# Kernel optimization log

Hardware: AMD Instinct MI355X
Metric: run time of the kernel (lower is better)

Reference implementation:

```python
import math
import jax, jax.numpy as jnp
from jax import lax

D_MODEL = 1024
BATCH = 16
SEQ = 2048
DEPTH = 2

RWKV_HEADS = 8
RWKV_HEAD_DIM = 64
RWKV_WIDTH = RWKV_HEADS * RWKV_HEAD_DIM
RWKV_DECAY_RANK = 64
RWKV_ICLR_RANK = 64
RWKV_GATE_RANK = 128
RWKV_SHIFT_COLS = 3 * RWKV_WIDTH + RWKV_DECAY_RANK + RWKV_ICLR_RANK + RWKV_GATE_RANK
RWKV_LN_EPS = 64e-5
SSD_HEADS = 8
SSD_HEAD_DIM = 64
SSD_WIDTH = SSD_HEADS * SSD_HEAD_DIM
SSD_GROUPS = 2
SSD_STATE = 128
SSD_CONV = 4
SSD_CHUNK = 128
SSD_XBC = SSD_WIDTH + 2 * SSD_GROUPS * SSD_STATE
SSD_NORM_EPS = 1e-5
S5_GROUP = 16
S5_GROUPS = 32
S5_WIDTH = S5_GROUP * S5_GROUPS
S5_STATE = 64
N_BRANCHES = 3
FFN_HIDDEN = -(-8 * D_MODEL // (3 * 256)) * 256
NORM_EPS = 1e-6
IN_COLS = RWKV_SHIFT_COLS + SSD_WIDTH + SSD_XBC + SSD_HEADS + S5_WIDTH + N_BRANCHES * D_MODEL


def _rms_norm(x, g, eps=NORM_EPS):
    xf = x.astype(jnp.float32)
    y = xf * lax.rsqrt(jnp.mean(xf * xf, axis=-1, keepdims=True) + eps)
    return (y * g.astype(jnp.float32)).astype(x.dtype)


def _token_shift(p):
    return jnp.pad(p, ((0, 0), (1, 0), (0, 0)))[:, :-1]


def _rwkv7_mixer(p, mu, w0, w_up, a0, a_up, g_up, k_k, k_a, r_k, ln_g, ln_b):
    f32 = jnp.float32
    bsz, T, _ = p.shape
    H, N, W = RWKV_HEADS, RWKV_HEAD_DIM, RWKV_WIDTH
    p = p + (_token_shift(p) - p) * mu
    r, k, v, wd, ad, gd = jnp.split(
        p, [W, 2 * W, 3 * W, 3 * W + RWKV_DECAY_RANK, 3 * W + RWKV_DECAY_RANK + RWKV_ICLR_RANK], axis=-1)
    w_log = -jax.nn.softplus(-(w0 + jnp.tanh(wd) @ w_up).astype(f32)) - 0.5
    decay = jnp.exp(-jnp.exp(w_log))
    a = jax.nn.sigmoid((a0 + ad @ a_up).astype(f32))
    g = jax.nn.sigmoid(gd) @ g_up
    heads = lambda t: t.reshape(bsz, T, H, N)
    kk = heads(k * k_k).astype(f32)
    kk = kk / jnp.maximum(jnp.linalg.norm(kk, axis=-1, keepdims=True), 1e-12)
    k = k.astype(f32) * (1.0 + (a - 1.0) * k_a)
    rh, kh, vh, wh, ah = heads(r.astype(f32)), heads(k), heads(v.astype(f32)), heads(decay), heads(a)

    def step(S, inp):
        r_t, w_t, k_t, v_t, kk_t, a_t = inp
        sa = jnp.einsum('bhvk,bhk->bhv', S, -kk_t)
        S = (S * w_t[:, :, None, :] + sa[..., None] * (kk_t * a_t)[:, :, None, :]
             + v_t[..., None] * k_t[:, :, None, :])
        return S, jnp.einsum('bhvk,bhk->bhv', S, r_t)

    tm = lambda t: jnp.moveaxis(t, 1, 0)
    S0 = jnp.zeros((bsz, H, N, N), f32)
    _, o = lax.scan(step, S0, (tm(rh), tm(wh), tm(kh), tm(vh), tm(kk), tm(ah)))
    o = jnp.moveaxis(o, 0, 1)
    mean = jnp.mean(o, axis=-1, keepdims=True)
    var = jnp.var(o, axis=-1, keepdims=True)
    o = ((o - mean) * lax.rsqrt(var + RWKV_LN_EPS)).reshape(bsz, T, W) * ln_g + ln_b
    bonus = jnp.sum(rh * kh * r_k, axis=-1, keepdims=True) * vh
    o = o + bonus.reshape(bsz, T, W)
    return (o * g).astype(p.dtype)


def _segsum(x):
    L = x.shape[-1]
    cs = jnp.cumsum(x, axis=-1)
    diff = cs[..., :, None] - cs[..., None, :]
    mask = jnp.tril(jnp.ones((L, L), dtype=bool))
    return jnp.where(mask, diff, -jnp.inf)


def _ssd_chunked(x, dA, Bm, Cm):
    b, T, H, P = x.shape
    G, N = Bm.shape[2], Bm.shape[3]
    J, L = H // G, SSD_CHUNK
    nc = T // L
    xc = x.reshape(b, nc, L, G, J, P)
    Bc = Bm.reshape(b, nc, L, G, N)
    Cc = Cm.reshape(b, nc, L, G, N)
    A = dA.reshape(b, nc, L, G, J).transpose(0, 3, 4, 1, 2)
    A_cs = jnp.cumsum(A, axis=-1)
    Lmat = jnp.exp(_segsum(A))
    scores = jnp.einsum('bclgn,bcsgn->bgcls', Cc, Bc)
    y_diag = jnp.einsum('bgjcls,bcsgjp->bclgjp', scores[:, :, None] * Lmat, xc)
    decay_states = jnp.exp(A_cs[..., -1:] - A_cs)
    states = jnp.einsum('bclgn,bgjcl,bclgjp->bcgjpn', Bc, decay_states, xc)
    states = jnp.concatenate([jnp.zeros_like(states[:, :1]), states], axis=1)
    chunk_decay = jnp.exp(_segsum(jnp.pad(A_cs[..., -1], ((0, 0), (0, 0), (0, 0), (1, 0)))))
    states = jnp.einsum('bgjzc,bcgjpn->bzgjpn', chunk_decay, states)[:, :-1]
    y_off = jnp.einsum('bclgn,bcgjpn,bgjcl->bclgjp', Cc, states, jnp.exp(A_cs))
    return (y_diag + y_off).reshape(b, T, H, P)


def _mamba2_mixer(z, xbc, dt_raw, conv_w, conv_b, dt_bias, a_log, d_skip, norm_g):
    f32 = jnp.float32
    bsz, T, _ = z.shape
    xbc = lax.conv_general_dilated(
        xbc, conv_w[:, None, :], window_strides=(1,), padding=[(SSD_CONV - 1, 0)],
        dimension_numbers=('NWC', 'WIO', 'NWC'), feature_group_count=SSD_XBC) + conv_b
    xbc = jax.nn.silu(xbc)
    xs, Bm, Cm = jnp.split(xbc, [SSD_WIDTH, SSD_WIDTH + SSD_GROUPS * SSD_STATE], axis=-1)
    xs = xs.astype(f32).reshape(bsz, T, SSD_HEADS, SSD_HEAD_DIM)
    Bm = Bm.astype(f32).reshape(bsz, T, SSD_GROUPS, SSD_STATE)
    Cm = Cm.astype(f32).reshape(bsz, T, SSD_GROUPS, SSD_STATE)
    dt = jax.nn.softplus((dt_raw + dt_bias).astype(f32))
    A = -jnp.exp(a_log.astype(f32))
    y = _ssd_chunked(xs * dt[..., None], dt * A, Bm, Cm) + xs * d_skip.astype(f32)[:, None]
    y = y.reshape(bsz, T, SSD_WIDTH) * jax.nn.silu(z.astype(f32))
    yg = y.reshape(bsz, T, SSD_GROUPS, SSD_WIDTH // SSD_GROUPS)
    yg = yg * lax.rsqrt(jnp.mean(yg * yg, axis=-1, keepdims=True) + SSD_NORM_EPS)
    return (yg.reshape(bsz, T, SSD_WIDTH) * norm_g).astype(z.dtype)


def _complex_affine_combine(e1, e2):
    a1r, a1i, b1r, b1i = e1
    a2r, a2i, b2r, b2i = e2
    return (a2r * a1r - a2i * a1i, a2r * a1i + a2i * a1r,
            a2r * b1r - a2i * b1i + b2r, a2r * b1i + a2i * b1r + b2i)


def _s5_mixer(u, lam_re, lam_im, log_step, b_re, b_im, c_re, c_im, d_skip, glu_w, glu_b):
    f32 = jnp.float32
    bsz, T, _ = u.shape
    G, N = S5_GROUPS, S5_STATE
    uf = u.astype(f32)
    lr, li = lam_re.astype(f32), lam_im.astype(f32)
    step = jnp.exp(log_step.astype(f32))[:, None]
    mag = jnp.exp(lr * step)
    ab_re, ab_im = mag * jnp.cos(li * step), mag * jnp.sin(li * step)
    den = lr * lr + li * li
    coef_re = ((ab_re - 1.0) * lr + ab_im * li) / den
    coef_im = (ab_im * lr - (ab_re - 1.0) * li) / den
    br, bi = b_re.astype(f32), b_im.astype(f32)
    bb_re = coef_re[..., None] * br - coef_im[..., None] * bi
    bb_im = coef_re[..., None] * bi + coef_im[..., None] * br
    ug = uf.reshape(bsz, T, G, S5_GROUP)
    bu_re = jnp.einsum('btgi,gni->btgn', ug, bb_re)
    bu_im = jnp.einsum('btgi,gni->btgn', ug, bb_im)
    a_re = jnp.broadcast_to(ab_re, (1, T, G, N))
    a_im = jnp.broadcast_to(ab_im, (1, T, G, N))
    _, _, s_re, s_im = lax.associative_scan(_complex_affine_combine, (a_re, a_im, bu_re, bu_im), axis=1)
    y = (jnp.einsum('btgn,gon->btgo', s_re, c_re.astype(f32))
         - jnp.einsum('btgn,gon->btgo', s_im, c_im.astype(f32)))
    y = y.reshape(bsz, T, S5_WIDTH) + d_skip.astype(f32) * uf
    zg = jax.nn.gelu(y)
    out = zg * jax.nn.sigmoid(zg @ glu_w.astype(f32) + glu_b.astype(f32))
    return out.astype(u.dtype)


def setup_inputs(seed: int = 0) -> dict:
    key = jax.random.key(seed)
    f32 = jnp.float32
    L = DEPTH

    def nrm(i, shape, scale=1.0):
        return jax.random.normal(jax.random.fold_in(key, i), shape, f32) * scale

    def unif(i, shape, lo, hi):
        return jax.random.uniform(jax.random.fold_in(key, i), shape, f32, lo, hi)

    ssd_dt = jnp.exp(unif(17, (L, SSD_HEADS), math.log(1e-3), math.log(1e-1)))
    return {
        "x": nrm(0, (BATCH, SEQ, D_MODEL)),
        "norm_mix": 1.0 + nrm(1, (L, D_MODEL), 0.02),
        "w_in": nrm(2, (L, D_MODEL, IN_COLS), D_MODEL ** -0.5),
        "rwkv_mu": unif(3, (L, RWKV_SHIFT_COLS), 0.0, 1.0),
        "rwkv_w0": jnp.linspace(-6.0, -1.0, RWKV_WIDTH, dtype=f32) + nrm(4, (L, RWKV_WIDTH), 0.1),
        "rwkv_w_up": nrm(5, (L, RWKV_DECAY_RANK, RWKV_WIDTH), 0.1 * RWKV_DECAY_RANK ** -0.5),
        "rwkv_a0": nrm(6, (L, RWKV_WIDTH), 0.1),
        "rwkv_a_up": nrm(7, (L, RWKV_ICLR_RANK, RWKV_WIDTH), 0.1 * RWKV_ICLR_RANK ** -0.5),
        "rwkv_g_up": nrm(8, (L, RWKV_GATE_RANK, RWKV_WIDTH), RWKV_GATE_RANK ** -0.5),
        "rwkv_k_k": 0.85 + nrm(9, (L, RWKV_WIDTH), 0.05),
        "rwkv_k_a": 1.0 + nrm(10, (L, RWKV_WIDTH), 0.05),
        "rwkv_r_k": nrm(11, (L, RWKV_HEADS, RWKV_HEAD_DIM), 0.1),
        "rwkv_ln_g": 1.0 + nrm(12, (L, RWKV_WIDTH), 0.02),
        "rwkv_ln_b": nrm(13, (L, RWKV_WIDTH), 0.02),
        "proj_a": nrm(14, (L, RWKV_WIDTH, D_MODEL), RWKV_WIDTH ** -0.5),
        "ssd_conv_w": nrm(15, (L, SSD_CONV, SSD_XBC), SSD_CONV ** -0.5),
        "ssd_conv_b": nrm(16, (L, SSD_XBC), 0.02),
        "ssd_dt_bias": ssd_dt + jnp.log(-jnp.expm1(-ssd_dt)),
        "ssd_a_log": jnp.log(unif(18, (L, SSD_HEADS), 1.0, 16.0)),
        "ssd_d": 1.0 + nrm(19, (L, SSD_HEADS), 0.02),
        "ssd_norm_g": 1.0 + nrm(20, (L, SSD_WIDTH), 0.02),
        "proj_b": nrm(21, (L, SSD_WIDTH, D_MODEL), SSD_WIDTH ** -0.5),
        "s5_lam_re": -0.5 + nrm(22, (L, S5_GROUPS, S5_STATE), 0.01),
        "s5_lam_im": math.pi * jnp.arange(S5_STATE, dtype=f32) + nrm(23, (L, S5_GROUPS, S5_STATE), 0.01),
        "s5_log_step": unif(24, (L, S5_GROUPS), math.log(1e-3), math.log(1e-1)),
        "s5_b_re": nrm(25, (L, S5_GROUPS, S5_STATE, S5_GROUP), (2.0 * S5_GROUP) ** -0.5),
        "s5_b_im": nrm(26, (L, S5_GROUPS, S5_STATE, S5_GROUP), (2.0 * S5_GROUP) ** -0.5),
        "s5_c_re": nrm(27, (L, S5_GROUPS, S5_GROUP, S5_STATE), S5_STATE ** -0.5),
        "s5_c_im": nrm(28, (L, S5_GROUPS, S5_GROUP, S5_STATE), S5_STATE ** -0.5),
        "s5_d": nrm(29, (L, S5_WIDTH)),
        "s5_glu_w": nrm(30, (L, S5_WIDTH, S5_WIDTH), S5_WIDTH ** -0.5),
        "s5_glu_b": nrm(31, (L, S5_WIDTH), 0.02),
        "proj_c": nrm(32, (L, S5_WIDTH, D_MODEL), S5_WIDTH ** -0.5),
        "w_out": nrm(33, (L, D_MODEL, D_MODEL), D_MODEL ** -0.5),
        "norm_ffn": 1.0 + nrm(34, (L, D_MODEL), 0.02),
# ... rest of the reference not shown
```

## Files before the change

kernel.hip:

```cpp
#include <hip/hip_runtime.h>
#include <hip/hip_cooperative_groups.h>
#include <cstdio>
#include <cstdint>
namespace cg = cooperative_groups;

namespace pg8 {
#define PG8_LAS __attribute__((address_space(3)))
typedef unsigned short bf16_t;
typedef short bf16x8 __attribute__((ext_vector_type(8)));
typedef float f32x4 __attribute__((ext_vector_type(4)));
typedef unsigned u32x4 __attribute__((ext_vector_type(4)));
constexpr int BM = 256, BK = 64, HALF = 128, HTB = HALF * BK * 2  , STAGE_BYTES = 8 * HTB, NXCD = 8, WGM = 4;

__host__ __device__ __forceinline__ int lds_byte(int r, int c) { const int st = (r >> 4) * 2 + (c >> 5), rr = r & 15, cc = c & 31, ob = rr * 64 + cc * 2; return st * 1024 + (ob ^ (((ob >> 9) & 1) << 5)); }
__host__ __device__ __forceinline__ void stage_rc(int b, int& R, int& C) { const int st = b / 1024, sb = b % 1024, swz = sb ^ (((sb >> 9) & 1) << 5); R = (st >> 1) * 16 + swz / 64; C = (st & 1) * 32 + (swz % 64) / 2; }
__host__ __device__ __forceinline__ int perm32(int rho) { const int n = rho >> 4, i = rho & 15; return 8 * (i >> 2) + 4 * n + (i & 3); }

struct Unit { int pm, pn; };
struct Gemm { const bf16_t* A; const bf16_t* Bt; int M, N, K; };

struct StaticOrder {
    int nM, nN, nwg, G, c;
    __host__ __device__ void init(int M, int N, int G_, int c_) { nM = M / BM; nN = N / BM; nwg = nM * nN; G = G_; c = c_; }
    __host__ __device__ bool next(int i, Unit& u) const {
// ... 398 lines not shown
        const float pr = AR[(15 - j) * 64 + n], pi = AI[(15 - j) * 64 + n];
        float v[2];
#pragma unroll
        for (int qq = 0; qq < 2; ++qq) { const float br = BBR[n * 16 + i + qq], bi = BBI[n * 16 + i + qq]; v[qq] = ri == 0 ? pr * br - pi * bi : pr * bi + pi * br; }
        *(unsigned*)(TM + (size_t)(256 + rr) * 256 + kk) = pk2(v[0], v[1]); }
    for (int e = tid; e < 64 * 64; e += NTHR) { const int nn = 64 * q + (e >> 6), n = e & 63, t = nn >> 4, o = nn & 15;
        const float cr = CR[o * 64 + n], ci = CI[o * 64 + n], pr = AR[(t + 1) * 64 + n], pi = AI[(t + 1) * 64 + n];
        *(unsigned*)(M3 + (size_t)nn * 128 + 2 * n) = pk2(cr * pr - ci * pi, -(cr * pi + ci * pr)); }
    __syncthreads();
}

template <bool WITH_DT, bool IN_BF> __device__ __forceinline__ void rmsnorm_rows(const void* X, const float* gamma, bf16_t* H, float* DT, const LAS float* wdt, int gw, int NGW, int lane) {
    lane = opq(lane);
    f32x4 g[4];
#pragma unroll
    for (int j = 0; j < 4; ++j) g[j] = *(const f32x4*)(gamma + 4 * lane + 256 * j);
    for (int m = gw; m < MTOK; m += 4 * NGW) {
        f32x4 v[4][4]; float s[4];
#pragma unroll
        for (int r = 0; r < 4; ++r) { const size_t xo = (size_t)(m + r * NGW) * DM + 4 * lane; s[r] = 0.f;
#pragma unroll
            for (int j = 0; j < 4; ++j) {
                if (IN_BF) { const u32x2 w = *(const u32x2*)((const bf16_t*)X + xo + 256 * j); v[r][j] = (f32x4){bf_lo(w.x), bf_hi(w.x), bf_lo(w.y), bf_hi(w.y)}; }
                else v[r][j] = *(const f32x4*)((const float*)X + xo + 256 * j);
                s[r] += (v[r][j].x * v[r][j].x + v[r][j].y * v[r][j].y) + (v[r][j].z * v[r][j].z + v[r][j].w * v[r][j].w); } }
#pragma unroll
        for (int r = 0; r < 4; ++r) {
            const float rinv = 1.f / sqrtf(wave_sum(s[r]) * (1.f / DM) + 1e-6f);
            bf16_t* hr = H + (size_t)(m + r * NGW) * DM + 4 * lane;
#pragma unroll
            for (int j = 0; j < 4; ++j) { v[r][j] = v[r][j] * rinv * g[j]; u32x2 o; o.x = pk2(v[r][j].x, v[r][j].y); o.y = pk2(v[r][j].z, v[r][j].w); *(u32x2*)(hr + 256 * j) = o; }
            if (WITH_DT) {
                float d[8];
#pragma unroll
                for (int q = 0; q < 8; ++q) { d[q] = 0.f;
#pragma unroll
                    for (int j = 0; j < 4; ++j) { const f32x4 w = *(const LAS f32x4*)(wdt + q * 1024 + 4 * lane + 256 * j); d[q] += (v[r][j].x * w.x + v[r][j].y * w.y) + (v[r][j].z * w.z + v[r][j].w * w.w); } }
#pragma unroll
                for (int q = 0; q < 8; ++q) d[q] = wave_sum(d[q]);
                if (lane == 0) { *(f32x4*)(DT + (size_t)(m + r * NGW) * 8) = (f32x4){d[0], d[1], d[2], d[3]}; *(f32x4*)(DT + (size_t)(m + r * NGW) * 8 + 4) = (f32x4){d[4], d[5], d[6], d[7]}; }
            }
        }
    }
}

__device__ __forceinline__ void phase_prep(KArgs ap_, int l, const void* X, LAS unsigned char* lds, int tid, int lane, int wave) {
    KArgs ap = ap_; asm volatile("" : "+s"(ap)); KArgsRef a = *ap; tid = opq(tid); lane = opq(lane);
    unsigned char* ws = a.ws;
    if ((int)blockIdx.x < 128) s5_prep(ap, l, blockIdx.x >> 2, blockIdx.x & 3, lds, tid);
    LAS float* scr = (LAS float*)(lds + wave * 8448);
    const int gw = blockIdx.x * NWAVES + wave, NGW = gridDim.x * NWAVES;
    const float* w_in = a.in[2] + (size_t)l * DM * IN_COLS;
    constexpr int I_WIN = 16 * 120, I_WG = 16 * 96, I_P = 8 * 32, I_GLU = 8 * 16, I_WOUT = 16 * 32, I_FIN = 16 * 176, I_FOUT = 44 * 32, I_UP = 16, I_GUP = 32;
    constexpr int NITEMS = I_WIN + I_WG + 3 * I_P + I_GLU + I_WOUT + I_FIN + I_FOUT + 2 * I_UP + I_GUP;
    const int NGWT = 3 * 128 * NWAVES;
    const int gwt = (int)blockIdx.x >= 128 ? ((int)blockIdx.x - 128) * NWAVES + wave : 2 * 128 * NWAVES + (int)blockIdx.x * NWAVES + wave;
    const int nslot = (int)blockIdx.x >= 128 ? 2 : 1;
    for (int sl = 0; sl < nslot; ++sl)
    for (int it = gwt + sl * 128 * NWAVES; it < NITEMS; it += NGWT) {
        int r = it;
        if (r < I_WIN) { const int kb = r / 120, nb = r % 120, n0 = 32 * nb, c0 = n0 < 3328 ? n0 : n0 + 8; tr_item(w_in, IN_COLS, 64 * kb, c0, (bf16_t*)(ws + WS_WIN), 1024, n0, scr, lane); continue; } r -= I_WIN;
        if (r < I_WG) { const int kb = r / 96, nb = r % 96, n0 = 32 * nb; tr_item(w_in, IN_COLS, 64 * kb, 3848 + n0, (bf16_t*)(ws + WS_WG), 1024, n0, scr, lane); continue; } r -= I_WG;
        if (r < I_P) { tr_item(a.in[14] + (size_t)l * 512 * 1024, 1024, 64 * (r / 32), 32 * (r % 32), (bf16_t*)(ws + WS_PA), 512, 32 * (r % 32), scr, lane); continue; } r -= I_P;
        if (r < I_P) { tr_item(a.in[21] + (size_t)l * 512 * 1024, 1024, 64 * (r / 32), 32 * (r % 32), (bf16_t*)(ws + WS_PB), 512, 32 * (r % 32), scr, lane); continue; } r -= I_P;
        if (r < I_P) { tr_item(a.in[32] + (size_t)l * 512 * 1024, 1024, 64 * (r / 32), 32 * (r % 32), (bf16_t*)(ws + WS_PC), 512, 32 * (r % 32), scr, lane); continue; } r -= I_P;
        if (r < I_GLU) { tr_item(a.in[30] + (size_t)l * 512 * 512, 512, 64 * (r / 16), 32 * (r % 16), (bf16_t*)(ws + WS_GLU), 512, 32 * (r % 16), scr, lane); continue; } r -= I_GLU;
        if (r < I_WOUT) { tr_item(a.in[33] + (size_t)l * 1024 * 1024, 1024, 64 * (r / 32), 32 * (r % 32), (bf16_t*)(ws + WS_WOUT), 1024, 32 * (r % 32), scr, lane); continue; } r -= I_WOUT;
        if (r < I_FIN) { const int kb = r / 176, nb = r % 176, c0 = ((nb >> 2) & 1) * FFH + 128 * (nb >> 3) + 32 * (nb & 3);
            tr_item(a.in[35] + (size_t)l * 1024 * 2 * FFH, 2 * FFH, 64 * kb, c0, (bf16_t*)(ws + WS_FIN), 1024, 32 * nb, scr, lane); continue; } r -= I_FIN;
        if (r < I_FOUT) { tr_item(a.in[36] + (size_t)l * FFH * 1024, 1024, 64 * (r / 32), 32 * (r % 32), (bf16_t*)(ws + WS_FOUT), FFH, 32 * (r % 32), scr, lane); continue; } r -= I_FOUT;
        if (r < I_UP) { tr_item(a.in[5] + (size_t)l * 64 * 512, 512, 0, 32 * r, (bf16_t*)(ws + WS_WUP), 64, 32 * r, scr, lane); continue; } r -= I_UP;
        if (r < I_UP) { tr_item(a.in[7] + (size_t)l * 64 * 512, 512, 0, 32 * r, (bf16_t*)(ws + WS_AUP), 64, 32 * r, scr, lane); continue; } r -= I_UP;
        tr_item(a.in[8] + (size_t)l * 128 * 512, 512, 64 * (r / 16), 32 * (r % 16), (bf16_t*)(ws + WS_GUP), 128, 32 * (r % 16), scr, lane);
    }
    __syncthreads();
    LAS float* wdt = (LAS float*)lds;
    for (int e = tid; e < 8192; e += NTHR) { const int k = e >> 3, q = e & 7; wdt[q * 1024 + k] = w_in[(size_t)k * IN_COLS + 3328 + q]; }
    __syncthreads();
    if (l == 0) rmsnorm_rows<true, false>(X, a.in[1] + l * DM, (bf16_t*)(ws + WS_H), (float*)(ws + WS_DT), wdt, gw, NGW, lane);
    else rmsnorm_rows<true, true>(X, a.in[1] + l * DM, (bf16_t*)(ws + WS_H), (float*)(ws + WS_DT), wdt, gw, NGW, lane);
    __syncthreads();
}

constexpr int R_CT = 16, R_NCH = SEQ / R_CT;
constexpr int R_BW = 0, R_BA = 9216, R_BG = 18432, R_AW = 35840, R_AA = 38144, R_AG = 40448, R_VEC2 = 44800, R_VEC3 = 85760, R_BON = 110336, R_INV = 111104, R_OB = 111168;
struct StepV { f32x4 n0, n1, w0, w1, b0, b1, k0, k1, r0, r1; f32x2 vv; };
__device__ __forceinline__ StepV rw_load(const LAS float* v2, const LAS float* vvb, int t, int jj, int rp) {
    StepV s; const LAS float* p = v2 + t * 64 + 8 * jj;
    s.n0 = *(const LAS f32x4*)(p); s.n1 = *(const LAS f32x4*)(p + 4);
    s.w0 = *(const LAS f32x4*)(p + 1024); s.w1 = *(const LAS f32x4*)(p + 1028);
    s.b0 = *(const LAS f32x4*)(p + 2048); s.b1 = *(const LAS f32x4*)(p + 2052);
    s.k0 = *(const LAS f32x4*)(p + 3072); s.k1 = *(const LAS f32x4*)(p + 3076);
    s.r0 = *(const LAS f32x4*)(p + 4096); s.r1 = *(const LAS f32x4*)(p + 4100);
    s.vv = *(const LAS f32x2*)(vvb + t * 64 + 2 * rp);
    return s;
}
template <int CTRL> __device__ __forceinline__ float dppb(float x) { return __builtin_bit_cast(float, __builtin_amdgcn_update_dpp(0, __builtin_bit_cast(int, x), CTRL, 0xf, 0xf, true)); }
__device__ __forceinline__ float red8b(float x) { x += dppb<0xB1>(x); x += dppb<0x4E>(x); x += dppb<0x141>(x); return x; }
__device__ __forceinline__ void rw_step(f32x2 (&S)[8], const StepV& s, LAS float* ob, int t, int jj, int rp) {
    const f32x2 nA[4] = {{s.n0.x, s.n0.y}, {s.n0.z, s.n0.w}, {s.n1.x, s.n1.y}, {s.n1.z, s.n1.w}};
    const f32x2 wA[4] = {{s.w0.x, s.w0.y}, {s.w0.z, s.w0.w}, {s.w1.x, s.w1.y}, {s.w1.z, s.w1.w}};
    const f32x2 bA[4] = {{s.b0.x, s.b0.y}, {s.b0.z, s.b0.w}, {s.b1.x, s.b1.y}, {s.b1.z, s.b1.w}};
    const f32x2 kA[4] = {{s.k0.x, s.k0.y}, {s.k0.z, s.k0.w}, {s.k1.x, s.k1.y}, {s.k1.z, s.k1.w}};
    const f32x2 rA[4] = {{s.r0.x, s.r0.y}, {s.r0.z, s.r0.w}, {s.r1.x, s.r1.y}, {s.r1.z, s.r1.w}};
    f32x2 a0 = S[0] * nA[0], a1 = S[4] * nA[0];
#pragma unroll
    for (int i = 1; i < 4; ++i) { a0 += S[i] * nA[i]; a1 += S[4 + i] * nA[i]; }
    float sa0 = red8b(a0.x + a0.y), sa1 = red8b(a1.x + a1.y);
    const float v0 = s.vv.x, v1 = s.vv.y;
#pragma unroll
    for (int i = 0; i < 4; ++i) { S[i] = S[i] * wA[i] + (bA[i] * sa0 + kA[i] * v0); S[4 + i] = S[4 + i] * wA[i] + (bA[i] * sa1 + kA[i] * v1); }
    f32x2 o0 = S[0] * rA[0], o1 = S[4] * rA[0];
#pragma unroll
    for (int i = 1; i < 4; ++i) { o0 += S[i] * rA[i]; o1 += S[4 + i] * rA[i]; }
    f32x2 o; o.x = red8b(o0.x + o0.y); o.y = red8b(o1.x + o1.y);
    if (jj == 0) *(LAS f32x2*)(ob + t * 64 + 2 * rp) = o;
}
__device__ __forceinline__ void rwkv_unit(KArgs ap_, int l, int b, int h, LAS unsigned char* lds, int tid, int lane, int wave) {
    KArgs ap = ap_; asm volatile("" : "+s"(ap)); KArgsRef a = *ap; tid = opq(tid); lane = opq(lane);
    unsigned char* ws = a.ws;
    const bf16_t* proj = (const bf16_t*)(ws + WS_PROJ);
    bf16_t* Ya = (bf16_t*)(ws + WS_YA);
    LAS bf16_t* BW = (LAS bf16_t*)(lds + R_BW); LAS bf16_t* BA = (LAS bf16_t*)(lds + R_BA); LAS bf16_t* BG = (LAS bf16_t*)(lds + R_BG);
    LAS bf16_t* AW = (LAS bf16_t*)(lds + R_AW); LAS bf16_t* AA = (LAS bf16_t*)(lds + R_AA); LAS bf16_t* AG = (LAS bf16_t*)(lds + R_AG);
    LAS float* VEC2 = (LAS float*)(lds + R_VEC2);
    LAS float* VEC3 = (LAS float*)(lds + R_VEC3);
    LAS float* BONP = (LAS float*)(lds + R_BON);
    LAS float* INV = (LAS float*)(lds + R_INV);
    LAS float* OBB = (LAS float*)(lds + R_OB);
    const float* mu = a.in[3] + l * 1792;
    const float* w0 = a.in[4] + l * 512 + 64 * h; const float* a0 = a.in[6] + l * 512 + 64 * h;
    const float* k_k = a.in[9] + l * 512 + 64 * h; const float* k_a = a.in[10] + l * 512 + 64 * h; const float* r_k = a.in[11] + l * 512 + 64 * h;
    const float* ln_g = a.in[12] + l * 512 + 64 * h; const float* ln_b = a.in[13] + l * 512 + 64 * h;
    { const bf16_t* wup = (const bf16_t*)(ws + WS_WUP) + (size_t)64 * h * 64; const bf16_t* aup = (const bf16_t*)(ws + WS_AUP) + (size_t)64 * h * 64; const bf16_t* gup = (const bf16_t*)(ws + WS_GUP) + (size_t)64 * h * 128;
      { const int n = tid >> 3, c = tid & 7; *(LAS u32x4*)(BW + n * 72 + 8 * c) = *(const u32x4*)(wup + n * 64 + 8 * c); *(LAS u32x4*)(BA + n * 72 + 8 * c) = *(const u32x4*)(aup + n * 64 + 8 * c); }
      for (int e = tid; e < 1024; e += NTHR) { const int n = e >> 4, c = e & 15; *(LAS u32x4*)(BG + n * 136 + 8 * c) = *(const u32x4*)(gup + n * 128 + 8 * c); } }
    const bool is_scan = wave < 4;
    const size_t rowbase = (size_t)b * SEQ;
    f32x2 S[8];
#pragma unroll
    for (int i = 0; i < 8; ++i) S[i] = (f32x2){0.f, 0.f};
    const int rp = (tid >> 3) & 31, jj = tid & 7;
    const int pt = tid & 255, pw = wave & 3;
    u32x4 RC[4], RP[4];
#pragma unroll
    for (int i = 0; i < 4; ++i) { RC[i] = (u32x4){0u, 0u, 0u, 0u}; RP[i] = (u32x4){0u, 0u, 0u, 0u}; }
    __syncthreads();

#define RW_LD(IDX, KIND, tok, colv, lcv, MU, DSTF, DSTB, LDB) do { \
    const int t_ = (cn_) * R_CT + (tok); const bf16_t* pr_ = proj + (rowbase + t_) * NPROJ + (colv); \
    RC[IDX] = *(const u32x4*)pr_; RP[IDX] = t_ > 0 ? *(const u32x4*)(pr_ - NPROJ) : (u32x4){0u, 0u, 0u, 0u}; } while (0)
#define RW_PAIR(IDX, KIND, tok, colv, lcv, MU, DSTF, DSTB, LDB) do { \
    float cur_[8], prv_[8], v_[8]; unpack8(RC[IDX], cur_); unpack8(RP[IDX], prv_); \
    { const f32x4 m0_ = *(const f32x4*)(mu + (colv)), m1_ = *(const f32x4*)(mu + (colv) + 4); \
      _Pragma("unroll") for (int e = 0; e < 4; ++e) { v_[e] = cur_[e] + (prv_[e] - cur_[e]) * m0_[e]; v_[4 + e] = cur_[4 + e] + (prv_[4 + e] - cur_[4 + e]) * m1_[e]; } } \
    if (KIND <= 2) { LAS float* d_ = (DSTF) + (tok) * 64 + (lcv); *(LAS f32x4*)d_ = (f32x4){v_[0], v_[1], v_[2], v_[3]}; *(LAS f32x4*)(d_ + 4) = (f32x4){v_[4], v_[5], v_[6], v_[7]}; \
        if (KIND == 1) { const f32x4 k0_ = *(const f32x4*)(k_k + (lcv)), k1_ = *(const f32x4*)(k_k + (lcv) + 4); float q_ = 0.f; _Pragma("unroll") for (int e = 0; e < 4; ++e) { const float x_ = v_[e] * k0_[e], y_ = v_[4 + e] * k1_[e]; q_ += x_ * x_ + y_ * y_; } q_ = red8b(q_); if (((lcv) >> 3) == 0) INV[tok] = __builtin_amdgcn_rsqf(fmaxf(q_, 1e-24f)); } } \
    else { if (KIND == 3) { _Pragma("unroll") for (int e = 0; e < 8; ++e) v_[e] = ftanh(v_[e]); } \
        if (KIND == 5) { _Pragma("unroll") for (int e = 0; e < 8; ++e) v_[e] = sigm(v_[e]); } \
        *(LAS u32x4*)((DSTB) + (tok) * (LDB) + (lcv)) = pack8(v_); } } while (0)
#define RW_FORPAIRS(OP) do { const int ln = opq(lane); \
    if (pw == 0) { _Pragma("unroll") for (int i = 0; i < 2; ++i) { const int tok = (ln >> 3) + 8 * i, lc = 8 * (ln & 7); \
            OP(2 * i, 3, tok, P_WD + lc, lc, muA, v2, AW, 72); OP(2 * i + 1, 4, tok, P_AD + lc, lc, muB, v2, AA, 72); } } \
    else if (pw == 1) { _Pragma("unroll") for (int i = 0; i < 2; ++i) { const int tok = (ln >> 4) + 4 * i, lc = 8 * (ln & 15), tok2 = (ln >> 3) + 8 * i, lc2 = 8 * (ln & 7); \
            OP(2 * i, 5, tok, P_GD + lc, lc, muA, v2, AG, 136); OP(2 * i + 1, 0, tok2, P_R + 64 * h + lc2, lc2, muB, v2 + 4096, AW, 72); } } \
    else if (pw == 2) { _Pragma("unroll") for (int i = 0; i < 2; ++i) { const int tok = 8 + (ln >> 4) + 4 * i, lc = 8 * (ln & 15), tok2 = (ln >> 3) + 8 * i, lc2 = 8 * (ln & 7); \
            OP(2 * i, 5, tok, P_GD + lc, lc, muA, v2, AG, 136); OP(2 * i + 1, 2, tok2, P_V + 64 * h + lc2, lc2, muB, v3, AW, 72); } } \
    else { _Pragma("unroll") for (int i = 0; i < 2; ++i) { const int tok = (ln >> 3) + 8 * i, lc = 8 * (ln & 7); \
            OP(i, 1, tok, P_K + 64 * h + lc, lc, muA, v2 + 3072, AW, 72); } } \
    } while (0)
#define RW_LOAD(cn) do { const int cn_ = (cn); LAS float* v2 = nullptr; LAS float* v3 = nullptr; (void)v2; (void)v3; RW_FORPAIRS(RW_LD); } while (0)
#define RW_PREP1(cn) do { const int cn_ = (cn); (void)cn_; \
    LAS float* v2 = VEC2 + (cn_ & 1) * 5120; LAS float* v3 = VEC3 + (cn_ % 3) * 2048; RW_FORPAIRS(RW_PAIR); } while (0)

#define RW_PREP2(cn) do { const int ln2 = opq(lane); const int r16 = ln2 & 15, q4 = ln2 >> 4, kq = 8 * q4, nn = 16 * pw + r16; \
    const float w0n = w0[nn], a0n = a0[nn], kkn = k_k[nn], kan = k_a[nn], rkn = r_k[nn]; \
    LAS float* v2 = VEC2 + ((cn) & 1) * 5120; LAS float* v3 = VEC3 + ((cn) % 3) * 2048; LAS float* bp = BONP + ((cn) % 3) * 64; \
    const f32x4 z4_ = {0.f, 0.f, 0.f, 0.f}; \
    f32x4 cw = MFMA16(ldsfrag(AW, r16, 72, kq), ldsfrag(BW, 16 * pw + r16, 72, kq), z4_); cw = MFMA16(ldsfrag(AW, r16, 72, 32 + kq), ldsfrag(BW, 16 * pw + r16, 72, 32 + kq), cw); \
    f32x4 ca = MFMA16(ldsfrag(AA, r16, 72, kq), ldsfrag(BA, 16 * pw + r16, 72, kq), z4_); ca = MFMA16(ldsfrag(AA, r16, 72, 32 + kq), ldsfrag(BA, 16 * pw + r16, 72, 32 + kq), ca); \
    f32x4 cgt = MFMA16(ldsfrag(AG, r16, 136, kq), ldsfrag(BG, 16 * pw + r16, 136, kq), z4_); \
    _Pragma("unroll") for (int ks = 1; ks < 4; ++ks) cgt = MFMA16(ldsfrag(AG, r16, 136, 32 * ks + kq), ldsfrag(BG, 16 * pw + r16, 136, 32 * ks + kq), cgt); \
    _Pragma("unroll") for (int j = 0; j < 4; ++j) { const int tok = 4 * q4 + j; \
        const float wv = __expf(-0.6065306597f * sigm(w0n + cw[j])); const float av = sigm(a0n + ca[j]); \
        const float kr = v2[3072 + tok * 64 + nn], rr = v2[4096 + tok * 64 + nn], inv = INV[tok]; \
        const float kk = kr * kkn * inv, kp = kr * (1.f + (av - 1.f) * kan); \
        v2[tok * 64 + nn] = -kk; v2[1024 + tok * 64 + nn] = wv; v2[2048 + tok * 64 + nn] = kk * av; v2[3072 + tok * 64 + nn] = kp; \
        v3[1024 + tok * 64 + nn] = cgt[j]; \
        float bs = rr * kp * rkn; bs = red16(bs); if (r16 == 0) bp[tok * 4 + pw] = bs; } \
    } while (0)

#define RW_FIN(cf) do { \
    const LAS float* ob = OBB + ((cf) & 1) * 1024; const LAS float* v3 = VEC3 + ((cf) % 3) * 2048; const LAS float* bp = BONP + ((cf) % 3) * 64; \
    const int pt_ = opq(pt); const int tok = pt_ >> 4, sub = pt_ & 15, n0 = 4 * sub; \
    const f32x4 o = *(const LAS f32x4*)(ob + tok * 64 + n0); \
    float s = (o.x + o.y) + (o.z + o.w); s = red16(s); \
    const float mean = s * (1.f / 64.f); const f32x4 d = o - mean; \
    float q = (d.x * d.x + d.y * d.y) + (d.z * d.z + d.w * d.w); q = red16(q); \
    const float rstd = __builtin_amdgcn_rsqf(q * (1.f / 64.f) + 64e-5f); \
    const f32x4 lg = *(const f32x4*)(ln_g + n0), lb = *(const f32x4*)(ln_b + n0); \
    const f32x4 vv = *(const LAS f32x4*)(v3 + tok * 64 + n0), gg = *(const LAS f32x4*)(v3 + 1024 + tok * 64 + n0); \
    const f32x4 bq = *(const LAS f32x4*)(bp + tok * 4); const float bon = (bq.x + bq.y) + (bq.z + bq.w); \
    const f32x4 y = (d * rstd * lg + lb + vv * bon) * gg; \
    u32x2 w; w.x = pk2(y.x, y.y); w.y = pk2(y.z, y.w); \
    *(u32x2*)(Ya + (rowbase + (cf) * R_CT + tok) * 512 + 64 * h + n0) = w; } while (0)

#define RW_SCAN8(c, t0) do { \
    const int a2_ = opq(R_VEC2 + ((c) & 1) * 20480 + 32 * jj), a3_ = opq(R_VEC3 + ((c) % 3) * 8192 + 8 * rp), ao_ = opq(R_OB + ((c) & 1) * 4096 + 8 * rp); \
    const LAS float* v2 = (const LAS float*)(lds + a2_); const LAS float* vvb = (const LAS float*)(lds + a3_); LAS float* ob = (LAS float*)(lds + ao_); \
    StepV cur = rw_load(v2, vvb, (t0), 0, 0); \
    _Pragma("unroll") for (int i = 0; i < 8; ++i) { StepV nxt; if (i < 7) nxt = rw_load(v2, vvb, (t0) + i + 1, 0, 0); \
        rw_step(S, cur, ob, (t0) + i, jj, 0); if (i < 7) cur = nxt; } } while (0)

    if (!is_scan) { RW_LOAD(0); RW_PREP1(0); RW_LOAD(1); }
    __syncthreads();
    if (!is_scan) RW_PREP2(0);
    __syncthreads();
#pragma unroll 1
    for (int c = 0; c < R_NCH; ++c) {
        if (is_scan) { RW_SCAN8(c, 0); } else { if (c + 1 < R_NCH) RW_PREP1(c + 1); if (c + 2 < R_NCH) RW_LOAD(c + 2); }
        __syncthreads();
        if (is_scan) { RW_SCAN8(c, 8); } else { if (c + 1 < R_NCH) RW_PREP2(c + 1); if (c >= 1) RW_FIN(c - 1); }
        __syncthreads();
    }
    if (!is_scan) RW_FIN(R_NCH - 1);
    __syncthreads();
#undef RW_PREP1
#undef RW_LOAD
#undef RW_LD
#undef RW_PAIR
#undef RW_FORPAIRS
#undef RW_PREP2
#undef RW_FIN
#undef RW_SCAN8
}

constexpr int S_LD = 136;
constexpr int S_CS = 0, S_BS = 34816, S_BT = 69632, S_XT = 104448, S_SB = 121856, S_ACS = 139264, S_DTV = 139776;
__device__ __forceinline__ void ssd_unit(KArgs ap_, int l, int b, int h, LAS unsigned char* lds, int tid, int lane, int wave) {
    KArgs ap = ap_; asm volatile("" : "+s"(ap)); KArgsRef a = *ap; tid = opq(tid); lane = opq(lane);
    unsigned char* ws = a.ws;
    const bf16_t* proj = (const bf16_t*)(ws + WS_PROJ);
    const float* dtraw = (const float*)(ws + WS_DT);
    bf16_t* Yb = (bf16_t*)(ws + WS_YB);
    LAS bf16_t* Cs = (LAS bf16_t*)(lds + S_CS); LAS bf16_t* Bs = (LAS bf16_t*)(lds + S_BS); LAS bf16_t* BT = (LAS bf16_t*)(lds + S_BT);
    LAS bf16_t* XT = (LAS bf16_t*)(lds + S_XT); LAS bf16_t* SB = (LAS bf16_t*)(lds + S_SB);
    LAS float* ACS = (LAS float*)(lds + S_ACS); LAS float* DTV = (LAS float*)(lds + S_DTV);
    const int g = h >> 2;
    const float* cw = a.in[15] + (size_t)l * 4 * 1024; const float* cb = a.in[16] + l * 1024;
    const float dtb = a.in[17][l * 8 + h], Ah = -expf(a.in[18][l * 8 + h]), Dh = a.in[19][l * 8 + h];
    const size_t rowbase = (size_t)b * SEQ;
    const int r16 = lane & 15, q4 = lane >> 4, kq = 8 * q4;
    f32x4 st[4];
#pragma unroll
    for (int i = 0; i < 4; ++i) st[i] = (f32x4){0.f, 0.f, 0.f, 0.f};
    for (int e = tid; e < 64 * S_LD / 2; e += NTHR) ((LAS unsigned*)SB)[e] = 0u;
    __syncthreads();
    for (int t0 = 0; t0 < SEQ; t0 += 128) {
        if (tid < 128) DTV[tid] = softplusf(dtraw[(rowbase + t0 + tid) * 8 + h] + dtb);
        __syncthreads();
        if (wave == 0) { const float a0 = DTV[2 * lane] * Ah, a1 = DTV[2 * lane + 1] * Ah; float s = a0 + a1;
#pragma unroll
            for (int o = 1; o < 64; o <<= 1) { const float t = __shfl_up(s, o); if (lane >= o) s += t; }
            ACS[2 * lane + 1] = s; ACS[2 * lane] = s - a1; }
        __syncthreads();
        const float acsL = ACS[127];
        for (int item = tid; item < 640; item += NTHR) {
            const int tg = item / 40, vec = item % 40, l0 = 8 * tg;
            int col, kind, lc;
            if (vec < 8) { kind = 0; lc = 8 * vec; col = P_XS + 64 * h + lc; }
            else if (vec < 24) { kind = 1; lc = 8 * (vec - 8); col = P_B + 128 * g + lc; }
            else { kind = 2; lc = 8 * (vec - 24); col = P_C + 128 * g + lc; }
            const int cc = col - P_XS;
            u32x4 in[11];
#pragma unroll
            for (int i = 0; i < 11; ++i) { const int t = t0 + l0 - 3 + i; in[i] = t >= 0 ? *(const u32x4*)(proj + (rowbase + t) * NPROJ + col) : (u32x4){0u, 0u, 0u, 0u}; }
            float wj[4][8], bias[8];
#pragma unroll
            for (int j = 0; j < 4; ++j) { const f32x4 x0 = *(const f32x4*)(cw + j * 1024 + cc), x1 = *(const f32x4*)(cw + j * 1024 + cc + 4);
                wj[j][0] = x0.x; wj[j][1] = x0.y; wj[j][2] = x0.z; wj[j][3] = x0.w; wj[j][4] = x1.x; wj[j][5] = x1.y; wj[j][6] = x1.z; wj[j][7] = x1.w; }
            { const f32x4 x0 = *(const f32x4*)(cb + cc), x1 = *(const f32x4*)(cb + cc + 4); bias[0] = x0.x; bias[1] = x0.y; bias[2] = x0.z; bias[3] = x0.w; bias[4] = x1.x; bias[5] = x1.y; bias[6] = x1.z; bias[7] = x1.w; }
            float out[8][8];
#pragma unroll
            for (int tt = 0; tt < 8; ++tt)
#pragma unroll
                for (int e = 0; e < 8; ++e) out[tt][e] = bias[e];
#pragma unroll
            for (int i = 0; i < 11; ++i) { float x[8]; unpack8(in[i], x);
#pragma unroll
                for (int j = 0; j < 4; ++j) { const int tt = i - j;
                    if (tt >= 0 && tt < 8) {
#pragma unroll
                        for (int e = 0; e < 8; ++e) out[tt][e] += wj[j][e] * x[e]; } } }
#pragma unroll
            for (int tt = 0; tt < 8; ++tt)
#pragma unroll
                for (int e = 0; e < 8; ++e) out[tt][e] = out[tt][e] * sigm(out[tt][e]);
            if (kind == 0) {
                float dtl[8];
#pragma unroll
                for (int tt = 0; tt < 8; ++tt) dtl[tt] = DTV[l0 + tt];
#pragma unroll
                for (int e = 0; e < 8; ++e) { float c[8];
#pragma unroll
                    for (int tt = 0; tt < 8; ++tt) c[tt] = out[tt][e] * dtl[tt];
                    *(LAS u32x4*)(XT + (lc + e) * S_LD + l0) = pack8(c); }
            } else if (kind == 1) {
                float dec[8];
#pragma unroll
                for (int tt = 0; tt < 8; ++tt) dec[tt] = __expf(acsL - ACS[l0 + tt]);
#pragma unroll
// ... 203 lines not shown
__device__ __forceinline__ XcdBarrier xcd_barrier_post(unsigned* bar, volatile LAS unsigned* st) {
    XcdBarrier b; b.bar = bar; b.x = xb_xcc_id(); b.st = st; b.G = gridDim.x;
    if (threadIdx.x == 0) (void)xb_add(&bar[XB_XCNT(b.x)], 1u);
    return b;
}
__device__ __forceinline__ void xcd_barrier_complete(unsigned* bar, unsigned x, unsigned G, unsigned& nloc, unsigned& nx) {
    unsigned sum, cnt, mine, sp = 0u;
    for (;;) {
        sum = 0u; cnt = 0u; mine = 0u;
#pragma unroll
        for (unsigned j = 0; j < 16; ++j) { const unsigned c = xb_ld(&bar[XB_XCNT(j)]); sum += c; cnt += (c > 0u) ? 1u : 0u; mine = (j == x) ? c : mine; }
        if (sum == G) break;
        __builtin_amdgcn_s_sleep(1);
        if ((++sp & 255u) == 0u) { if (xb_ld(&bar[XB_TMO])) break; if (sp > XB_SPIN_CAP) { atomicAdd(&bar[XB_TMO], 1u); break; } }
    }
    nloc = mine > 0u ? mine : 1u; nx = cnt > 0u ? cnt : 1u;
}

__device__ __forceinline__ void xcd_barrier(const XcdBarrier& b) {
    asm volatile("s_waitcnt vmcnt(0)" ::: "memory");
    __syncthreads();
    if (threadIdx.x == 0) {
        unsigned* bar = b.bar;
        __builtin_amdgcn_s_waitcnt(0);
        unsigned nloc = b.st[0], nx = b.st[1];
        if (nloc == 0u) { xcd_barrier_complete(bar, b.x, b.G, nloc, nx); b.st[0] = nloc; b.st[1] = nx; }
        const unsigned old = xb_add(&bar[XB_XSUB(b.x)], 1u);
        const unsigned gen = old / nloc;
        if (old + 1u == (gen + 1u) * nloc) {
            __builtin_amdgcn_fence(__ATOMIC_RELEASE, "agent");
            asm volatile("s_waitcnt vmcnt(0)" ::: "memory");
            const unsigned og = xb_add(&bar[XB_TOP], 1u);
            const unsigned tg = og / nx;
            if (og + 1u == (tg + 1u) * nx) xb_add(&bar[XB_TOPGEN], 1u);
            else XB_SPIN(xb_ld(&bar[XB_TOPGEN]) == tg, bar);
            __builtin_amdgcn_fence(__ATOMIC_ACQUIRE, "agent");
            xb_add(&bar[XB_XGEN(b.x)], 1u);
            asm volatile("s_waitcnt vmcnt(0)" ::: "memory");
        } else {
            XB_SPIN(xb_ld(&bar[XB_XGEN(b.x)]) == gen, bar);
            __builtin_amdgcn_fence(__ATOMIC_ACQUIRE, "agent");
            asm volatile("s_waitcnt vmcnt(0)" ::: "memory");
        }
    }
    __syncthreads();
}


#ifndef PHM
#define PHM 63
#endif
#define GEMM_PHASE(EPI, AOFF, BOFF, N_, K_, E_) do { pg8::Gemm g_{(const pg8::bf16_t*)(ws + (AOFF)), (const pg8::bf16_t*)(ws + (BOFF)), MTOK, (N_), (K_)}; pg8::StaticOrder S_; S_.init(MTOK, (N_), (int)gridDim.x, (int)blockIdx.x); \
    pg8::gemm_phase<EPI, pg8::StaticOrder, true, true>(lds, g_, S_, (E_)); } while (0)
#define FRESH() KArgs ap = kargs(); unsigned char* ws = ap->ws; (void)ws

__global__ void __launch_bounds__(NTHR, 2) hybrid_fwd(Args a_unused) {
    extern __shared__ __attribute__((aligned(16))) unsigned char lds_raw[];
    LAS unsigned char* lds = (LAS unsigned char*)lds_raw;
    cg::grid_group grid = cg::this_grid();
    volatile LAS unsigned* bst = (volatile LAS unsigned*)(lds + LDS_BYTES - 64);
    if (threadIdx.x < 4) bst[threadIdx.x] = 0u;
    __syncthreads();
    XcdBarrier xbar = xcd_barrier_post((unsigned*)kargs()->ws, bst);
    XcdBarrier xsub = xbar;
    if ((int)blockIdx.x >= 128) { xsub = xcd_barrier_post((unsigned*)kargs()->ws + 4096, bst + 2); xsub.G = gridDim.x - 128; }
    grid.sync();
    const int tid = threadIdx.x, lane = tid & 63, wave = __builtin_amdgcn_readfirstlane(tid >> 6);
    const int gw = blockIdx.x * NWAVES + wave, NGW = gridDim.x * NWAVES;
#pragma unroll 1
    for (int l = 0; l < DEPTH; ++l) {
        { FRESH();
#ifndef NO_PREP
          phase_prep(ap, l, l == 0 ? (const void*)ap->in[0] : (const void*)ap->out, lds, tid, lane, wave);
#endif
        }
        xcd_barrier(xbar);
        if (PHM & 1) { FRESH(); pg8::EpiStore E{(bf16_t*)(ws + WS_PROJ), NPROJ}; GEMM_PHASE(pg8::EpiStore, WS_H, WS_WIN, NPROJ, 1024, E); }
        xcd_barrier(xbar);
#ifndef REPC
#define REPC 1
#endif
#pragma unroll 1
        for (int rep = 0; rep < REPC; ++rep) { FRESH();
          if ((int)blockIdx.x < 128) {
#ifndef NO_RWKV
            rwkv_unit(ap, l, blockIdx.x >> 3, blockIdx.x & 7, lds, tid, lane, wave);
#endif
          } else { const int u = blockIdx.x - 128;
#ifndef NO_SSD
#ifndef REPS
#define REPS 1
#endif
#pragma unroll 1
            for (int rs = 0; rs < REPS; ++rs) ssd_unit(ap, l, u >> 3, u & 7, lds, tid, lane, wave);
#endif
#ifndef NO_S5
#pragma unroll 1
            for (int s = u; s < 512; s += 128) s5_unit(ap, l, s >> 5, s & 31, lds, tid, lane, wave);
#endif
            xcd_barrier(xsub);
            { KArgs ap3 = kargs(); ssd_norm_rows(ap3, l, u * NWAVES + wave, 128 * NWAVES, lane); }
            { KArgs ap3 = kargs(); unsigned char* ws3 = ap3->ws;
              pg8::Gemm g_{(const pg8::bf16_t*)(ws3 + WS_ZG), (const pg8::bf16_t*)(ws3 + WS_GLU), MTOK, 512, 512}; pg8::StaticOrder S_; S_.init(MTOK, 512, 128, u);
              pg8::EpiGlu EG{(const bf16_t*)(ws3 + WS_ZG), (bf16_t*)(ws3 + WS_YC), ap3->in[31] + l * 512}; pg8::gemm_phase<pg8::EpiGlu, pg8::StaticOrder, true, true>(lds, g_, S_, EG); }
            { KArgs ap2 = kargs(); unsigned char* ws2 = ap2->ws;
              pg8::Gemm g_{(const pg8::bf16_t*)(ws2 + WS_H), (const pg8::bf16_t*)(ws2 + WS_WG + (size_t)2 * 1024 * 1024 * 2), MTOK, 1024, 1024}; pg8::StaticOrder S_; S_.init(MTOK, 1024, 128, u);
              pg8::EpiSigU8 E8{ws2 + WS_GC8}; pg8::gemm_phase<pg8::EpiSigU8, pg8::StaticOrder, true, true>(lds, g_, S_, E8); }
          } }
        xcd_barrier(xbar);
        if (PHM & 4) {
            { FRESH(); pg8::EpiStore ES{(bf16_t*)(ws + WS_TT), 1024}; GEMM_PHASE(pg8::EpiStore, WS_YA, WS_PA, 1024, 512, ES); }
            { FRESH(); pg8::EpiGate<true> EG{(const bf16_t*)(ws + WS_TT), (bf16_t*)(ws + WS_MERGED)}; GEMM_PHASE(pg8::EpiGate<true>, WS_H, WS_WG, 1024, 1024, EG); }
            { FRESH(); pg8::EpiStore ES{(bf16_t*)(ws + WS_TT), 1024}; GEMM_PHASE(pg8::EpiStore, WS_YB, WS_PB, 1024, 512, ES); }
            { FRESH(); pg8::EpiGate<false> EG{(const bf16_t*)(ws + WS_TT), (bf16_t*)(ws + WS_MERGED)}; GEMM_PHASE(pg8::EpiGate<false>, WS_H, WS_WG + (size_t)1024 * 1024 * 2, 1024, 1024, EG); }
            { FRESH(); pg8::EpiMulAccU8 EM{ws + WS_GC8, (bf16_t*)(ws + WS_MERGED)}; GEMM_PHASE(pg8::EpiMulAccU8, WS_YC, WS_PC, 1024, 512, EM); }
        }
        xcd_barrier(xbar);
        if (PHM & 8) { FRESH();
            if (l == 0) { pg8::EpiResid<false> E{(const void*)ap->in[0], (bf16_t*)ap->out}; GEMM_PHASE(pg8::EpiResid<false>, WS_MERGED, WS_WOUT, 1024, 1024, E); }
            else { pg8::EpiResid<true> E{(const void*)ap->out, (bf16_t*)ap->out}; GEMM_PHASE(pg8::EpiResid<true>, WS_MERGED, WS_WOUT, 1024, 1024, E); } }
        xcd_barrier(xbar);
        { FRESH(); rmsnorm_rows<false, true>((const void*)ap->out, ap->in[34] + l * DM, (bf16_t*)(ws + WS_H), nullptr, nullptr, gw, NGW, lane); }
        xcd_barrier(xbar);
        if (PHM & 16) { FRESH(); pg8::EpiSwiglu E{(bf16_t*)(ws + WS_ACT)}; GEMM_PHASE(pg8::EpiSwiglu, WS_H, WS_FIN, 2 * FFH, 1024, E); }
        xcd_barrier(xbar);
        if (PHM & 32) { FRESH(); pg8::EpiResid<true> E{(const void*)ap->out, l == DEPTH - 1 ? (bf16_t*)(ws + WS_XF) : (bf16_t*)ap->out}; GEMM_PHASE(pg8::EpiResid<true>, WS_ACT, WS_FOUT, 1024, FFH, E); }
        xcd_barrier(xbar);
    }
    { KArgs ap = kargs(); final_norm_rows((const bf16_t*)(ap->ws + WS_XF), ap->out, ap->in[37], gw, NGW, lane); }
}

extern "C" void kernel_launch(void* const* d_in, const int* in_sizes, int n_in, void* d_out, int out_size, void* d_ws, size_t ws_size, hipStream_t stream) {
    static int grid = 0;
    if (grid == 0) {
        if (n_in != 38 || out_size != MTOK * DM || ws_size < WS_END) { fprintf(stderr, "kernel_launch: unexpected problem (n_in %d out %d ws %zu, need %zu)\n", n_in, out_size, ws_size, (size_t)WS_END); grid = -1; return; }
        int dev = 0, cus = 0, per_cu = 0;
        (void)hipGetDevice(&dev); (void)hipDeviceGetAttribute(&cus, hipDeviceAttributeMultiprocessorCount, dev);
        if (hipFuncSetAttribute((const void*)hybrid_fwd, hipFuncAttributeMaxDynamicSharedMemorySize, LDS_BYTES) != hipSuccess) { fprintf(stderr, "kernel_launch: hipFuncSetAttribute failed\n"); grid = -1; return; }
        if (hipOccupancyMaxActiveBlocksPerMultiprocessor(&per_cu, (const void*)hybrid_fwd, NTHR, LDS_BYTES) != hipSuccess || per_cu < 1) { fprintf(stderr, "kernel_launch: occupancy query says %d\n", per_cu); per_cu = 1; }
        (void)hipGetLastError();
        grid = cus;
        if (grid != 256) { fprintf(stderr, "kernel_launch: expected 256 CUs, got %d\n", grid); grid = -1; return; }
    }
    if (grid < 0) return;
    Args a{};
    for (int i = 0; i < 38; ++i) a.in[i] = (const float*)d_in[i];
    a.out = (float*)d_out; a.ws = (unsigned char*)d_ws;
    (void)hipMemsetAsync(d_ws, 0, 32768, stream);
    void* args[] = {&a};
    hipError_t e = hipLaunchCooperativeKernel((const void*)hybrid_fwd, dim3(grid), dim3(NTHR), args, LDS_BYTES, stream);
    if (e != hipSuccess) fprintf(stderr, "cooperative launch failed: %s (grid %d)\n", hipGetErrorString(e), grid);
}
```

Before: 3.813 ms.

## Precompute RWKV low-rank activations in a grid-wide pass before the scan

Adds a grid-wide pass that applies token shift plus tanh/sigmoid to the RWKV decay/iclr/gate low-rank columns for all tokens and stores them as bf16 in a scratch area after the output. The per-head RWKV units then copy these precomputed activations into LDS instead of recomputing them, so the prep waves do less work. Each of the 8 heads per batch previously redid this shared computation. The cost is an extra global write/read and an additional grid barrier before the mixer phase.

```diff
diff --git a/kernel.hip b/kernel.hip
--- a/kernel.hip
+++ b/kernel.hip
@@ -504,6 +504,34 @@
     __syncthreads();
 }
 
+__device__ __forceinline__ void rwkv_act_pass(KArgs ap_, int l, int tid) {
+    KArgs ap = ap_; asm volatile("" : "+s"(ap)); KArgsRef a = *ap; tid = opq(tid);
+    const bf16_t* proj = (const bf16_t*)(a.ws + WS_PROJ);
+    bf16_t* ACT = (bf16_t*)a.out + (size_t)MTOK * 1024;
+    const int gt = blockIdx.x * NTHR + tid, GT = gridDim.x * NTHR;
+    const int vec = gt & 31, col = P_WD + 8 * vec;
+    const float* mu = a.in[3] + l * 1792 + col;
+    const f32x4 m0 = *(const f32x4*)mu, m1 = *(const f32x4*)(mu + 4);
+    for (int i = gt; i < MTOK * 32; i += 4 * GT) {
+        u32x4 c[4], p[4];
+#pragma unroll
+        for (int r = 0; r < 4; ++r) { const int row = (i + r * GT) >> 5; const bf16_t* pr = proj + (size_t)row * NPROJ + col;
+            c[r] = *(const u32x4*)pr; p[r] = (row & (SEQ - 1)) ? *(const u32x4*)(pr - NPROJ) : (u32x4){0u, 0u, 0u, 0u}; }
+#pragma unroll
+        for (int r = 0; r < 4; ++r) { const int row = (i + r * GT) >> 5;
+            float cu[8], pv[8], v[8]; unpack8(c[r], cu); unpack8(p[r], pv);
+#pragma unroll
+            for (int e = 0; e < 4; ++e) { v[e] = cu[e] + (pv[e] - cu[e]) * m0[e]; v[4 + e] = cu[4 + e] + (pv[4 + e] - cu[4 + e]) * m1[e]; }
+            if (vec < 8) {
+#pragma unroll
+                for (int e = 0; e < 8; ++e) v[e] = ftanh(v[e]); }
+            else if (vec >= 16) {
+#pragma unroll
+                for (int e = 0; e < 8; ++e) v[e] = sigm(v[e]); }
+            *(u32x4*)(ACT + (size_t)row * 256 + 8 * vec) = pack8(v); }
+    }
+}
+
 constexpr int R_CT = 16, R_NCH = SEQ / R_CT;
 constexpr int R_BW = 0, R_BA = 9216, R_BG = 18432, R_AW = 35840, R_AA = 38144, R_AG = 40448, R_VEC2 = 44800, R_VEC3 = 85760, R_BON = 110336, R_INV = 111104, R_OB = 111168;
 struct StepV { f32x4 n0, n1, w0, w1, b0, b1, k0, k1, r0, r1; f32x2 vv; };
@@ -564,9 +592,10 @@
     for (int i = 0; i < 8; ++i) S[i] = (f32x2){0.f, 0.f};
     const int rp = (tid >> 3) & 31, jj = tid & 7;
     const int pt = tid & 255, pw = wave & 3;
-    u32x4 RC[4], RP[4];
-#pragma unroll
-    for (int i = 0; i < 4; ++i) { RC[i] = (u32x4){0u, 0u, 0u, 0u}; RP[i] = (u32x4){0u, 0u, 0u, 0u}; }
+    const bf16_t* ACT = (const bf16_t*)a.out + (size_t)MTOK * 1024;
+    u32x4 RC[2], RP[2], CC[2];
+#pragma unroll
+    for (int i = 0; i < 2; ++i) { RC[i] = (u32x4){0u, 0u, 0u, 0u}; RP[i] = (u32x4){0u, 0u, 0u, 0u}; CC[i] = (u32x4){0u, 0u, 0u, 0u}; }
     __syncthreads();
 
 #define RW_LD(IDX, KIND, tok, colv, lcv, MU, DSTF, DSTB, LDB) do { \
@@ -582,18 +611,18 @@
         if (KIND == 5) { _Pragma("unroll") for (int e = 0; e < 8; ++e) v_[e] = sigm(v_[e]); } \
         *(LAS u32x4*)((DSTB) + (tok) * (LDB) + (lcv)) = pack8(v_); } } while (0)
 #define RW_FORPAIRS(OP) do { const int ln = opq(lane); \
-    if (pw == 0) { _Pragma("unroll") for (int i = 0; i < 2; ++i) { const int tok = (ln >> 3) + 8 * i, lc = 8 * (ln & 7); \
-            OP(2 * i, 3, tok, P_WD + lc, lc, muA, v2, AW, 72); OP(2 * i + 1, 4, tok, P_AD + lc, lc, muB, v2, AA, 72); } } \
-    else if (pw == 1) { _Pragma("unroll") for (int i = 0; i < 2; ++i) { const int tok = (ln >> 4) + 4 * i, lc = 8 * (ln & 15), tok2 = (ln >> 3) + 8 * i, lc2 = 8 * (ln & 7); \
-            OP(2 * i, 5, tok, P_GD + lc, lc, muA, v2, AG, 136); OP(2 * i + 1, 0, tok2, P_R + 64 * h + lc2, lc2, muB, v2 + 4096, AW, 72); } } \
-    else if (pw == 2) { _Pragma("unroll") for (int i = 0; i < 2; ++i) { const int tok = 8 + (ln >> 4) + 4 * i, lc = 8 * (ln & 15), tok2 = (ln >> 3) + 8 * i, lc2 = 8 * (ln & 7); \
-            OP(2 * i, 5, tok, P_GD + lc, lc, muA, v2, AG, 136); OP(2 * i + 1, 2, tok2, P_V + 64 * h + lc2, lc2, muB, v3, AW, 72); } } \
-    else { _Pragma("unroll") for (int i = 0; i < 2; ++i) { const int tok = (ln >> 3) + 8 * i, lc = 8 * (ln & 7); \
-            OP(i, 1, tok, P_K + 64 * h + lc, lc, muA, v2 + 3072, AW, 72); } } \
+    if (pw == 0) { _Pragma("unroll") for (int i = 0; i < 2; ++i) { const int tok = (ln >> 3) + 8 * i, lc = 8 * (ln & 7); OP(i, 0, tok, P_R + 64 * h + lc, lc, muA, v2 + 4096, AW, 72); } } \
+    else if (pw == 1) { _Pragma("unroll") for (int i = 0; i < 2; ++i) { const int tok = (ln >> 3) + 8 * i, lc = 8 * (ln & 7); OP(i, 2, tok, P_V + 64 * h + lc, lc, muA, v3, AW, 72); } } \
+    else { const int tok = (ln >> 3) + 8 * (pw - 2), lc = 8 * (ln & 7); OP(0, 1, tok, P_K + 64 * h + lc, lc, muA, v2 + 3072, AW, 72); } \
     } while (0)
-#define RW_LOAD(cn) do { const int cn_ = (cn); LAS float* v2 = nullptr; LAS float* v3 = nullptr; (void)v2; (void)v3; RW_FORPAIRS(RW_LD); } while (0)
+#define RW_CPLD(cn) do { const int pt_ = opq(pt); _Pragma("unroll") for (int i = 0; i < 2; ++i) { const int ix_ = pt_ + 256 * i; \
+        CC[i] = *(const u32x4*)(ACT + (rowbase + (cn) * R_CT + (ix_ >> 5)) * 256 + 8 * (ix_ & 31)); } } while (0)
+#define RW_CPST() do { const int pt_ = opq(pt); _Pragma("unroll") for (int i = 0; i < 2; ++i) { const int ix_ = pt_ + 256 * i, tk_ = ix_ >> 5, vc_ = ix_ & 31; \
+        const int ad_ = vc_ < 8 ? R_AW + tk_ * 144 + 16 * vc_ : (vc_ < 16 ? R_AA + tk_ * 144 + 16 * (vc_ - 8) : R_AG + tk_ * 272 + 16 * (vc_ - 16)); \
+        *(LAS u32x4*)(lds + ad_) = CC[i]; } } while (0)
+#define RW_LOAD(cn) do { const int cn_ = (cn); LAS float* v2 = nullptr; LAS float* v3 = nullptr; (void)v2; (void)v3; RW_FORPAIRS(RW_LD); RW_CPLD(cn_); } while (0)
 #define RW_PREP1(cn) do { const int cn_ = (cn); (void)cn_; \
-    LAS float* v2 = VEC2 + (cn_ & 1) * 5120; LAS float* v3 = VEC3 + (cn_ % 3) * 2048; RW_FORPAIRS(RW_PAIR); } while (0)
+    LAS float* v2 = VEC2 + (cn_ & 1) * 5120; LAS float* v3 = VEC3 + (cn_ % 3) * 2048; RW_FORPAIRS(RW_PAIR); RW_CPST(); } while (0)
 
 #define RW_PREP2(cn) do { const int ln2 = opq(lane); const int r16 = ln2 & 15, q4 = ln2 >> 4, kq = 8 * q4, nn = 16 * pw + r16; \
     const float w0n = w0[nn], a0n = a0[nn], kkn = k_k[nn], kan = k_a[nn], rkn = r_k[nn]; \
@@ -649,6 +678,8 @@
     __syncthreads();
 #undef RW_PREP1
 #undef RW_LOAD
+#undef RW_CPLD
+#undef RW_CPST
 #undef RW_LD
 #undef RW_PAIR
 #undef RW_FORPAIRS
@@ -1018,6 +1049,7 @@
 #endif
 #pragma unroll 1
         for (int rep = 0; rep < REPC; ++rep) { FRESH();
+          rwkv_act_pass(ap, l, tid); xcd_barrier(xbar);
           if ((int)blockIdx.x < 128) {
 #ifndef NO_RWKV
             rwkv_unit(ap, l, blockIdx.x >> 3, blockIdx.x & 7, lds, tid, lane, wave);
```

New measurement: 3.708 ms. 2.8% less time.
